# Kernel optimization log

Measured on AMD Instinct MI355X. Metric: run time of the kernel, lower is better.

Reference implementation:

```python
import math
import jax, jax.numpy as jnp
from jax import lax

D_MODEL = 1024
BATCH = 2
SEQ = 16384
DEPTH = 4

N_MIXERS = 4
EPS = 1e-6
CONV_WIDTH = 1024
CONV_K = 3
FOX_HEADS = 8
FOX_HEAD_DIM = 128
FOX_WIDTH = FOX_HEADS * FOX_HEAD_DIM
Q_BLOCK = 128
GDN_HEADS = 8
GDN_HEAD_DIM = 128
GDN_WIDTH = GDN_HEADS * GDN_HEAD_DIM
GDN_CONV_K = 4
GDN_CHUNK = 64
SWA_HEADS = 16
SWA_KV_HEADS = 4
SWA_GROUP = SWA_HEADS // SWA_KV_HEADS
SWA_HEAD_DIM = 64
SWA_WIDTH = SWA_HEADS * SWA_HEAD_DIM
SWA_KV_WIDTH = SWA_KV_HEADS * SWA_HEAD_DIM
WINDOW = 128
ROPE_THETA = 10000.0

N_CONV_LAYERS = (DEPTH + 3) // 4
N_FOX_LAYERS = (DEPTH + 2) // 4
N_GDN_LAYERS = (DEPTH + 1) // 4
N_SWA_LAYERS = DEPTH // 4


def rms_norm(x, w):
    x32 = x.astype(jnp.float32)
    y = x32 * lax.rsqrt(jnp.mean(x32 * x32, axis=-1, keepdims=True) + EPS)
    return (y * w.astype(jnp.float32)).astype(x.dtype)


def causal_conv(u, w):
    K = w.shape[0]
    S = u.shape[1]
    up = jnp.pad(u, ((0, 0), (K - 1, 0), (0, 0)))
    out = up[:, 0:S] * w[0]
    for k in range(1, K):
        out = out + up[:, k:k + S] * w[k]
    return out


def rope(x, positions):
    d = x.shape[-1]
    half = d // 2
    inv_freq = ROPE_THETA ** (-jnp.arange(half, dtype=jnp.float32) / half)
    ang = positions.astype(jnp.float32)[..., None] * inv_freq
    cos = jnp.cos(ang)[:, :, None, :]
    sin = jnp.sin(ang)[:, :, None, :]
    x32 = x.astype(jnp.float32)
    x1, x2 = x32[..., :half], x32[..., half:]
    return jnp.concatenate([x1 * cos - x2 * sin, x2 * cos + x1 * sin], axis=-1).astype(x.dtype)


def conv_mixer(h, w_in, w_conv, w_out):
    proj = h @ w_in
    b_gate, c_gate, v, z = jnp.split(proj, 4, axis=-1)
    y = b_gate * causal_conv(c_gate * v, w_conv)
    return (y * jax.nn.silu(z)) @ w_out


def fox_mixer(h, w_in, b_f, w_out):
    B_, S, _ = h.shape
    H, d = FOX_HEADS, FOX_HEAD_DIM
    proj = h @ w_in
    q, k, v, z, f_logit = jnp.split(proj, [FOX_WIDTH, 2 * FOX_WIDTH, 3 * FOX_WIDTH, 4 * FOX_WIDTH], axis=-1)
    q = q.reshape(B_, S, H, d)
    k = k.reshape(B_, S, H, d)
    v = v.reshape(B_, S, H, d)
    log_f = jax.nn.log_sigmoid((f_logit + b_f).astype(jnp.float32))
    c = jnp.cumsum(log_f, axis=1)
    c_keys = c.transpose(0, 2, 1)
    nblk = S // Q_BLOCK
    q_blocks = q.reshape(B_, nblk, Q_BLOCK, H, d).transpose(1, 0, 2, 3, 4)
    c_blocks = c.reshape(B_, nblk, Q_BLOCK, H).transpose(1, 0, 3, 2)
    scale = 1.0 / math.sqrt(d)
    k_pos = jnp.arange(S)

    def block(args):
        i, q_i, c_i = args
        s = jnp.einsum('bqhd,bkhd->bhqk', q_i, k).astype(jnp.float32) * scale
        decay = c_i[..., :, None] - c_keys[:, :, None, :]
        q_pos = i * Q_BLOCK + jnp.arange(Q_BLOCK)
        mask = k_pos[None, :] <= q_pos[:, None]
        logits = jnp.where(mask, s + decay, -jnp.inf)
        p = jax.nn.softmax(logits, axis=-1)
        return jnp.einsum('bhqk,bkhd->bqhd', p.astype(v.dtype), v)

    o = lax.map(block, (jnp.arange(nblk), q_blocks, c_blocks))
    o = o.transpose(1, 0, 2, 3, 4).reshape(B_, S, FOX_WIDTH)
    return (o * jax.nn.silu(z)) @ w_out


def chunk_gated_delta(q, k, v, g, beta):
    B_, S, H, dk = q.shape
    dv = v.shape[-1]
    C = GDN_CHUNK
    n = S // C
    f32 = jnp.float32

    def chunks(t):
        return t.astype(f32).reshape(B_, n, C, H, -1).transpose(0, 3, 1, 2, 4)

    q, k, v = chunks(q), chunks(k), chunks(v)
    beta = beta.astype(f32).reshape(B_, n, C, H).transpose(0, 3, 1, 2)
    g_cum = jnp.cumsum(g.astype(f32).reshape(B_, n, C, H).transpose(0, 3, 1, 2), axis=-1)
    k_beta = k * beta[..., None]
    v_beta = v * beta[..., None]
    idx = jnp.arange(C)
    causal = idx[:, None] >= idx[None, :]
    strict = idx[:, None] > idx[None, :]
    diff = g_cum[..., :, None] - g_cum[..., None, :]
    decay = jnp.where(causal, jnp.exp(jnp.where(causal, diff, 0.0)), 0.0)
    L = jnp.where(strict, jnp.einsum('bhnid,bhnjd->bhnij', k_beta, k) * decay, 0.0)
    eye = jnp.eye(C, dtype=f32)
    T = lax.linalg.triangular_solve(eye + L, jnp.broadcast_to(eye, L.shape), left_side=True, lower=True, unit_diagonal=True)
    u = T @ v_beta
    w = T @ (k_beta * jnp.exp(g_cum)[..., None])
    qk = jnp.where(causal, jnp.einsum('bhnid,bhnjd->bhnij', q, k) * decay, 0.0)
    g_last = g_cum[..., -1]
    k_dec = k * jnp.exp(g_last[..., None] - g_cum)[..., None]
    q_dec = q * jnp.exp(g_cum)[..., None]

    def to_scan(t):
        return jnp.moveaxis(t, 2, 0)

    def step(state, xs):
        qd, kd, u_c, w_c, qk_c, gl = xs
        v_new = u_c - w_c @ state
        o = qd @ state + qk_c @ v_new
        state = state * jnp.exp(gl)[..., None, None] + jnp.einsum('bhck,bhcv->bhkv', kd, v_new)
        return state, o

    state0 = jnp.zeros((B_, H, dk, dv), f32)
    xs = (to_scan(q_dec), to_scan(k_dec), to_scan(u), to_scan(w), to_scan(qk), to_scan(g_last))
    _, o = lax.scan(step, state0, xs)
    return o.transpose(1, 0, 3, 2, 4).reshape(B_, S, H, dv)


def gdn_mixer(h, w_in, w_conv, a_log, dt_bias, w_onorm, w_out):
    B_, S, _ = h.shape
    H, d = GDN_HEADS, GDN_HEAD_DIM
    proj = h @ w_in
    qkv, z, beta_logit, a_logit = jnp.split(proj, [3 * GDN_WIDTH, 4 * GDN_WIDTH, 4 * GDN_WIDTH + H], axis=-1)
    qkv = jax.nn.silu(causal_conv(qkv, w_conv))
    q, k, v = jnp.split(qkv, 3, axis=-1)
    q = q.reshape(B_, S, H, d).astype(jnp.float32)
    k = k.reshape(B_, S, H, d).astype(jnp.float32)
    v = v.reshape(B_, S, H, d)
    q = q * lax.rsqrt(jnp.sum(q * q, axis=-1, keepdims=True) + EPS) * (1.0 / math.sqrt(d))
    k = k * lax.rsqrt(jnp.sum(k * k, axis=-1, keepdims=True) + EPS)
    beta = jax.nn.sigmoid(beta_logit.astype(jnp.float32))
    g = -jnp.exp(a_log.astype(jnp.float32)) * jax.nn.softplus(a_logit.astype(jnp.float32) + dt_bias.astype(jnp.float32))
    o = chunk_gated_delta(q, k, v, g, beta)
    o = o * lax.rsqrt(jnp.mean(o * o, axis=-1, keepdims=True) + EPS) * w_onorm.astype(jnp.float32)
    o = o.reshape(B_, S, GDN_WIDTH).astype(h.dtype)
    return (o * jax.nn.silu(z)) @ w_out


def swa_mixer(h, positions, w_in, sinks, w_out):
    B_, S, _ = h.shape
    Hk, G, d = SWA_KV_HEADS, SWA_GROUP, SWA_HEAD_DIM
    proj = h @ w_in
    q, k, v, z = jnp.split(proj, [SWA_WIDTH, SWA_WIDTH + SWA_KV_WIDTH, SWA_WIDTH + 2 * SWA_KV_WIDTH], axis=-1)
    q = rope(q.reshape(B_, S, SWA_HEADS, d), positions)
    k = rope(k.reshape(B_, S, Hk, d), positions)
    v = v.reshape(B_, S, Hk, d)
    W = WINDOW
    nblk = S // W
    qb = q.reshape(B_, nblk, W, Hk, G, d)

    def band(t):
        tb = t.reshape(B_, nblk, W, Hk, d)
        prev = jnp.pad(tb, ((0, 0), (1, 0), (0, 0), (0, 0), (0, 0)))[:, :-1]
        return jnp.concatenate([prev, tb], axis=2)

    kk, vv = band(k), band(v)
    s = jnp.einsum('bnqhgd,bnkhd->bnhgqk', qb, kk).astype(jnp.float32) * (1.0 / math.sqrt(d))
    q_idx = jnp.arange(W)[:, None] + W
    k_idx = jnp.arange(2 * W)[None, :]
    rel = q_idx - k_idx
    blk = jnp.arange(nblk)[:, None, None]
    mask = (rel >= 0) & (rel < WINDOW) & (blk * W + k_idx - W >= 0)
    logits = jnp.where(mask[None, :, None, None, :, :], s, -jnp.inf)
    sink = sinks.astype(jnp.float32).reshape(1, 1, Hk, G, 1, 1)
    m = jnp.maximum(jnp.max(logits, axis=-1, keepdims=True), sink)
    e = jnp.exp(logits - m)
    p = e / (jnp.sum(e, axis=-1, keepdims=True) + jnp.exp(sink - m))
    o = jnp.einsum('bnhgqk,bnkhd->bnqhgd', p.astype(vv.dtype), vv).reshape(B_, S, SWA_WIDTH)
    return (o * jax.nn.silu(z)) @ w_out


def setup_inputs(seed: int = 0) -> dict:
    key = jax.random.key(seed)
    ks = jax.random.split(key, 24)
    f32 = jnp.float32
    D = D_MODEL

    def lin(k, shape):
        return jax.random.normal(k, shape, f32) * (shape[-2] ** -0.5)

    x = jax.random.normal(ks[0], (BATCH, SEQ, D), f32)
    offset = jax.random.randint(ks[1], (BATCH, 1), 0, 1024, dtype=jnp.int32)
    positions = offset + jnp.arange(SEQ, dtype=jnp.int32)[None, :]
    norm_w = 1.0 + 0.1 * jax.random.normal(ks[2], (DEPTH, D), f32)
    final_norm_w = 1.0 + 0.1 * jax.random.normal(ks[3], (D,), f32)
    conv_w_in = lin(ks[4], (N_CONV_LAYERS, D, 4 * CONV_WIDTH))
    conv_w_conv = jax.random.normal(ks[5], (N_CONV_LAYERS, CONV_K, CONV_WIDTH), f32) * (CONV_K ** -0.5)
    conv_w_out = lin(ks[6], (N_CONV_LAYERS, CONV_WIDTH, D))
    fox_w_in = lin(ks[7], (N_FOX_LAYERS, D, 4 * FOX_WIDTH + FOX_HEADS))
    fox_b_f = jax.random.uniform(ks[8], (N_FOX_LAYERS, FOX_HEADS), f32, 1.0, 5.0)
    fox_w_out = lin(ks[9], (N_FOX_LAYERS, FOX_WIDTH, D))
    gdn_w_in = lin(ks[10], (N_GDN_LAYERS, D, 4 * GDN_WIDTH + 2 * GDN_HEADS))
    gdn_w_conv = jax.random.normal(ks[11], (N_GDN_LAYERS, GDN_CONV_K, 3 * GDN_WIDTH), f32) * (GDN_CONV_K ** -0.5)
    gdn_a_log = jnp.log(jax.random.uniform(ks[12], (N_GDN_LAYERS, GDN_HEADS), f32, 1.0, 16.0))
    dt = jnp.exp(jax.random.uniform(ks[13], (N_GDN_LAYERS, GDN_HEADS), f32, math.log(1e-3), math.log(1e-1)))
    gdn_dt_bias = dt + jnp.log(-jnp.expm1(-dt))
    gdn_norm_w = 1.0 + 0.1 * jax.random.normal(ks[14], (N_GDN_LAYERS, GDN_HEAD_DIM), f32)
# ... rest of the reference not shown
```

## Files before the change

kernel.hip:

```cpp
#include <hip/hip_runtime.h>
#include <hip/hip_cooperative_groups.h>
#include <cstdio>
#include <cstdint>
namespace cg = cooperative_groups;

#define DI __device__ __forceinline__
#define LAS __attribute__((address_space(3)))
#define GAS __attribute__((address_space(1)))
typedef unsigned short bf16;
typedef unsigned v4u __attribute__((ext_vector_type(4)));
typedef unsigned v2u __attribute__((ext_vector_type(2)));
typedef float f32x4 __attribute__((ext_vector_type(4)));
typedef float f32x16 __attribute__((ext_vector_type(16)));
typedef short bf16x8 __attribute__((ext_vector_type(8)));

constexpr int NBATCH = 2, SEQ = 16384, TT = NBATCH * SEQ, DM = 1024;
constexpr float EPS = 1e-6f;
constexpr int NWAVES = 8, NTHR = 512;
constexpr size_t MiB = 1u << 20;
constexpr size_t WS_W0I = 0, WS_W0O = 8 * MiB, WS_W1I = 10 * MiB, WS_W1O = 18 * MiB, WS_W2I = 20 * MiB, WS_W2O = 28 * MiB, WS_W3I = 30 * MiB, WS_W3O = 35 * MiB;
constexpr size_t WS_LOGF = 38 * MiB;
constexpr size_t WS_CUM = 39 * MiB;
constexpr size_t WS_GL = 40 * MiB;
constexpr size_t WS_HALO = 48 * MiB;
// ... 18 lines not shown
DI float silu_f(float x) { return x / (1.f + __expf(-x)); }
DI float softplus_f(float x) { return fmaxf(x, 0.f) + log1pf(__expf(-fabsf(x))); }
namespace pg8 {
#define PG8_LAS __attribute__((address_space(3)))
typedef unsigned short bf16_t;
typedef short bf16x8 __attribute__((ext_vector_type(8)));
typedef float f32x4 __attribute__((ext_vector_type(4)));
typedef unsigned u32x4 __attribute__((ext_vector_type(4)));
constexpr int BM = 256, BK = 64, HALF = 128, HTB = HALF * BK * 2  , STAGE_BYTES = 8 * HTB, NXCD = 8, WGM = 8;

__host__ __device__ __forceinline__ int lds_byte(int r, int c) { const int st = (r >> 4) * 2 + (c >> 5), rr = r & 15, cc = c & 31, ob = rr * 64 + cc * 2; return st * 1024 + (ob ^ (((ob >> 9) & 1) << 5)); }
__host__ __device__ __forceinline__ void stage_rc(int b, int& R, int& C) { const int st = b / 1024, sb = b % 1024, swz = sb ^ (((sb >> 9) & 1) << 5); R = (st >> 1) * 16 + swz / 64; C = (st & 1) * 32 + (swz % 64) / 2; }
__host__ __device__ __forceinline__ int perm32(int rho) { const int n = rho >> 4, i = rho & 15; return 8 * (i >> 2) + 4 * n + (i & 3); }

struct Unit { int pm, pn; };
struct Gemm { const bf16_t* A; const bf16_t* Bt; int M, N, K; };

struct StaticOrder {
    int nM, nN, nwg, G, c;
    __host__ __device__ void init(int M, int N, int G_, int c_) { nM = M / BM; nN = N / BM; nwg = nM * nN; G = G_; c = c_; }
    __host__ __device__ bool next(int i, Unit& u) const {
        const long L = (long)i * G + c; if (L >= nwg) return false;
        int wgid = (int)L; { const int q = nwg / NXCD, r = nwg % NXCD, xcd = wgid % NXCD, off = wgid / NXCD; wgid = (xcd < r ? xcd * (q + 1) : r * (q + 1) + (xcd - r) * q) + off; }
        const int nig = WGM * nN, gid = wgid / nig, fm = gid * WGM, gsz = (nM - fm) < WGM ? (nM - fm) : WGM;
        u.pm = fm + ((wgid % nig) % gsz); u.pn = (wgid % nig) / gsz; return true;
    }
    __device__ __forceinline__ void a_ready(const Unit&) const {}
    __device__ __forceinline__ void done(const Unit&) const {}
};

__device__ __forceinline__ unsigned cvt_pk_bf16(float lo, float hi) { unsigned r; asm volatile("v_cvt_pk_bf16_f32 %0, %1, %2" : "=v"(r) : "v"(lo), "v"(hi)); return r; }
struct EpiStore {
    static constexpr bool PERM = true, AFTER_DRAIN = false;
    bf16_t* O; int ldc; bf16_t* HALO; float* KP;
    __device__ __forceinline__ void operator()(const f32x4 (&acc)[2][2][4][2], const Unit& u, int wr, int wc, int fr, int fq) const {
        const int row0 = u.pm * BM + wr * 64 + fr; const int col0 = u.pn * BM + wc * 32 + 8 * fq;
#pragma unroll
        for (int ai = 0; ai < 2; ++ai)
#pragma unroll
            for (int m = 0; m < 4; ++m) { const int row = row0 + ai * HALF + m * 16; bf16_t* rowp = O + (size_t)row * ldc + col0;
#pragma unroll
                for (int bj = 0; bj < 2; ++bj) { const f32x4 v0 = acc[ai][bj][m][0], v1 = acc[ai][bj][m][1];
                    u32x4 w; w.x = cvt_pk_bf16(v0[0], v0[1]); w.y = cvt_pk_bf16(v0[2], v0[3]); w.z = cvt_pk_bf16(v1[0], v1[1]); w.w = cvt_pk_bf16(v1[2], v1[3]);
                    *(u32x4*)(rowp + bj * HALF) = w;
                    if (KP != nullptr && (u.pn >> 2) == 1) { float s = 0.f;
#pragma unroll
                        for (int i = 0; i < 4; ++i) { const unsigned ww = (i == 0) ? w.x : (i == 1 ? w.y : (i == 2 ? w.z : w.w));
                            const float lo = __builtin_bit_cast(float, ww << 16), hi = __builtin_bit_cast(float, ww & 0xffff0000u); s += lo * lo + hi * hi; }
                        s += __shfl_xor(s, 16); s += __shfl_xor(s, 32);
                        if (fq == 0) KP[((size_t)row * 8 + 2 * (u.pn - 4) + bj) * 4 + wc] = s; }
                    if (HALO != nullptr && m == 3 && fr >= 13 && (col0 + bj * HALF) < 3072)
                        *(u32x4*)(HALO + ((size_t)(row >> 6) * 3 + (fr - 13)) * 3072 + col0 + bj * HALF) = w;
                } }
    }
};
template <bool RB, bool OB, bool PSUM = false>
struct EpiRes {
    static constexpr bool PERM = true, AFTER_DRAIN = false;
    const void* R; void* O; float* PS;
    __device__ __forceinline__ void operator()(const f32x4 (&acc)[2][2][4][2], const Unit& u, int wr, int wc, int fr, int fq) const {
        const int row0 = u.pm * BM + wr * 64 + fr; const int col0 = u.pn * BM + wc * 32 + 8 * fq;
#pragma unroll
        for (int ai = 0; ai < 2; ++ai)
#pragma unroll
            for (int m = 0; m < 4; ++m) { const size_t off = (size_t)(row0 + ai * HALF + m * 16) * 1024 + col0; float ssq = 0.f;
#pragma unroll
                for (int bj = 0; bj < 2; ++bj) {
                    f32x4 r0, r1;
                    if constexpr (RB) { const u32x4 w = *(const u32x4*)((const bf16_t*)R + off + bj * HALF);
                        r0 = (f32x4){__builtin_bit_cast(float, w.x << 16), __builtin_bit_cast(float, w.x & 0xffff0000u), __builtin_bit_cast(float, w.y << 16), __builtin_bit_cast(float, w.y & 0xffff0000u)};
                        r1 = (f32x4){__builtin_bit_cast(float, w.z << 16), __builtin_bit_cast(float, w.z & 0xffff0000u), __builtin_bit_cast(float, w.w << 16), __builtin_bit_cast(float, w.w & 0xffff0000u)}; }
                    else { r0 = *(const f32x4*)((const float*)R + off + bj * HALF); r1 = *(const f32x4*)((const float*)R + off + bj * HALF + 4); }
                    const f32x4 v0 = r0 + acc[ai][bj][m][0], v1 = r1 + acc[ai][bj][m][1];
                    if constexpr (OB) { u32x4 w; w.x = cvt_pk_bf16(v0[0], v0[1]); w.y = cvt_pk_bf16(v0[2], v0[3]); w.z = cvt_pk_bf16(v1[0], v1[1]); w.w = cvt_pk_bf16(v1[2], v1[3]);
                        *(u32x4*)((bf16_t*)O + off + bj * HALF) = w;
                        if constexpr (PSUM) {
#pragma unroll
                            for (int i = 0; i < 4; ++i) { const unsigned ww = (i == 0) ? w.x : (i == 1 ? w.y : (i == 2 ? w.z : w.w));
                                const float lo = __builtin_bit_cast(float, ww << 16), hi = __builtin_bit_cast(float, ww & 0xffff0000u); ssq += lo * lo + hi * hi; } } }
                    else { *(f32x4*)((float*)O + off + bj * HALF) = v0; *(f32x4*)((float*)O + off + bj * HALF + 4) = v1; }
                }
                if constexpr (PSUM) { ssq += __shfl_xor(ssq, 16); ssq += __shfl_xor(ssq, 32);
                    if (fq == 0) PS[(size_t)(row0 + ai * HALF + m * 16) * 16 + u.pn * 4 + wc] = ssq; } }
// ... 429 lines not shown
        float y[4];
#pragma unroll
        for (int e = 0; e < 4; ++e) y[e] = b[e] * (w0[e] * cm2[e] + w1[e] * cm1[e] + w2[e] * cv[e]) * silu_f(z[e]);
        v2u o; o.x = pk2(y[0], y[1]); o.y = pk2(y[2], y[3]);
        *(v2u*)(Y + ((size_t)g * 64 + r) * 1024 + ch0) = o;
    }
}
DI int crow32(int i, int hi) { return (i & 3) + 8 * (i >> 2) + 4 * hi; }
DI int perm16(int p) { return (p & 3) | ((p & 4) << 1) | ((p & 8) >> 1); }
#define MFMA32(a, b, c) __builtin_amdgcn_mfma_f32_32x32x16_bf16((a), (b), (c), 0, 0, 0)
#define MFMA16(a, b, c) __builtin_amdgcn_mfma_f32_16x16x32_bf16((a), (b), (c), 0, 0, 0)

DI void fox_cumsum(const float* LOGF, float* CUM, int bh, LAS unsigned char* lds, int tid) {
    LAS double* tot = (LAS double*)lds;
    const int b = bh >> 3, h = bh & 7;
    const float* src = LOGF + ((size_t)b * SEQ + 32 * tid) * 8 + h;
    float v[32]; double s = 0.0;
#pragma unroll
    for (int i = 0; i < 32; ++i) { v[i] = src[i * 8]; s += (double)v[i]; }
    double inc = s;
    const int ln = tid & 63, wv = tid >> 6;
#pragma unroll
    for (int o = 1; o < 64; o <<= 1) { const double t = __shfl_up(inc, o); if (ln >= o) inc += t; }
    if (ln == 63) tot[wv] = inc;
    __syncthreads();
    double pre = inc - s;
    for (int i = 0; i < wv; ++i) pre += tot[i];
    float* dst = CUM + (size_t)bh * SEQ + 32 * tid;
#pragma unroll
    for (int i = 0; i < 32; ++i) { pre += (double)v[i]; dst[i] = (float)pre; }
    __syncthreads();
}

DI void fox_norms_phase(const float* KP, float* NRMT, int gw, int NGW, int lane) {
    for (int it = gw; it < 16 * 256; it += NGW) {
        const int bh = it >> 8, tl = it & 255, b = bh >> 3, h = bh & 7;
        const size_t row = (size_t)b * SEQ + 64 * tl + lane;
        const f32x4 p = *(const f32x4*)(KP + (row * 8 + h) * 4);
        float mk = (p[0] + p[1]) + (p[2] + p[3]);
#pragma unroll
        for (int o = 1; o < 64; o <<= 1) mk = fmaxf(mk, __shfl_xor(mk, o));
        if (lane == 0) NRMT[(size_t)it * 2 + 1] = mk;
    }
}

constexpr int FX_KB = 64 * 272, FX_VB = 64 * 320;
typedef short v4i16_t __attribute__((ext_vector_type(4)));
DI v4i16_t fx_vtr(const LAS unsigned char* p) { return __builtin_amdgcn_ds_read_tr16_b64_v4i16((LAS v4i16_t*)p); }
DI void fox_attn_phase(const bf16* PROJ, const float* CUM, bf16* Y, const float* NRMT, unsigned* QCTR, LAS unsigned char* lds, int bid, int G, int tid, int wave, int lane) {
    LAS unsigned char* Kb = lds; LAS unsigned char* Vb = lds + 2 * FX_KB; LAS float* Bs = (LAS float*)(lds + 2 * FX_KB + 2 * FX_VB);
    const int r = lane & 31, hi = lane >> 5;
    const float SQD = 11.313708498984761f;
    const float c2 = 0.08838834764831845f * 1.4426950408889634f;
    LAS unsigned* Qs = (LAS unsigned*)(lds + 2 * FX_KB + 2 * FX_VB + 512);
    LAS float* Mq = (LAS float*)(lds + 2 * FX_KB + 2 * FX_VB + 704);
    LAS float* Ms = (LAS float*)(lds + 2 * FX_KB + 2 * FX_VB + 576);
    for (;;) {
        if (tid == 0) Qs[0] = atomicAdd(QCTR, 1u);
        __syncthreads();
        const int e = (int)Qs[0];
        __syncthreads();
        if (e >= 1024) break;
        {
            const int bh = e & 15, qb = 63 - (e >> 4), b = bh >> 3, h = bh & 7;
            const int q0 = qb * 256, ntiles = 4 * (qb + 1);
            const float cref = CUM[(size_t)bh * SEQ + q0];
            const int qmin = q0 + 32 * wave;
            bf16x8 Qf[8];
            { const bf16* qp = PROJ + ((size_t)b * SEQ + qmin + r) * 4096 + h * 128 + 8 * hi;
#pragma unroll
              for (int ks = 0; ks < 8; ++ks) Qf[ks] = *(const bf16x8*)(qp + 16 * ks); }
            { float qn = 0.f;
#pragma unroll
              for (int ks = 0; ks < 8; ++ks) { const v4u w = __builtin_bit_cast(v4u, Qf[ks]);
// ... 190 lines not shown
        { const int isq = wave >> 2, m = wave & 3, r16 = lane & 15, q = lane >> 4;
          LAS bf16* As = isq ? QB : KB;
          bf16x8 af[4];
#pragma unroll
          for (int s = 0; s < 4; ++s) af[s] = *(const LAS bf16x8*)(As + (16 * m + r16) * 136 + 32 * s + 8 * q);
#pragma unroll
          for (int nt = 0; nt < 4; ++nt) { f32x4 acc = (f32x4){0.f, 0.f, 0.f, 0.f};
#pragma unroll
              for (int s = 0; s < 4; ++s) { const bf16x8 bfr = *(const LAS bf16x8*)(KB + (16 * nt + r16) * 136 + 32 * s + 8 * q); acc = MFMA16(af[s], bfr, acc); }
#pragma unroll
              for (int jj = 0; jj < 4; ++jj) { const int i = 16 * m + 4 * q + jj, j = 16 * nt + r16;
                  const float dec = __expf(fminf(gcS[i] - gcS[j], 0.f));
                  if (!isq) Lm[i * 65 + j] = (i > j) ? acc[jj] * btS[i] * dec : 0.f;
                  else QKm[i * 65 + j] = (i >= j) ? acc[jj] * dec : 0.f; } }
        }
        __syncthreads();
        const float gl = gcS[63];
        if (wave == 0) {
            const int blk = lane >> 4, col = lane & 15; const LAS float* Lb = Lm + (16 * blk) * 65 + 16 * blk;
            float t[16];
#pragma unroll
            for (int r = 0; r < 16; ++r) { float a = (r == col) ? 1.f : 0.f;
#pragma unroll
                for (int x = 0; x < r; ++x) a -= Lb[r * 65 + x] * t[x];
                t[r] = a; }
#pragma unroll
            for (int r = 0; r < 16; ++r) Tm[(16 * blk + r) * 65 + 16 * blk + col] = t[r];
        } else {
#pragma unroll 1
            for (int p0 = tid - 64; p0 < 4608; p0 += 448) {
                const int sect = p0 >> 10, p = p0 & 1023, l = p & 63, f = p >> 6, q = l >> 4, r16 = l & 15;
                v4u o;
                bf16* dst;
                if (sect < 2) {
                    const int m = f >> 2, s = f & 3, i = 16 * m + r16, c0 = 32 * s + 4 * q;
                    LAS bf16* src = (sect == 0 ? QB : KB) + i * 136 + c0;
                    const v2u x0 = *(const LAS v2u*)src, x1 = *(const LAS v2u*)(src + 16);
                    const float eg = __expf(gcS[i]); const float sc = (sect == 0) ? eg : -btS[i] * eg;
                    o.x = pk2(bflo(x0.x) * sc, bfhi(x0.x) * sc); o.y = pk2(bflo(x0.y) * sc, bfhi(x0.y) * sc);
                    o.z = pk2(bflo(x1.x) * sc, bfhi(x1.x) * sc); o.w = pk2(bflo(x1.y) * sc, bfhi(x1.y) * sc);
                    dst = PROJ + (t0 + (p >> 4)) * 4096 + (sect == 0 ? 0 : 1024) + h * 128 + (p & 15) * 8;
                } else if (sect == 2) {
                    const int w = p >> 7, ll = (p & 127) >> 1, half = p & 1; float y[8];
#pragma unroll
                    for (int jj = 0; jj < 8; ++jj) { const int m = half * 2 + (jj >> 2), rowi = 16 * m + 4 * (ll >> 4) + (jj & 3);
                        y[jj] = bf2f(VBt[rowi * 136 + 16 * w + (ll & 15)]) * btS[rowi]; }
                    o.x = pk2(y[0], y[1]); o.y = pk2(y[2], y[3]); o.z = pk2(y[4], y[5]); o.w = pk2(y[6], y[7]);
                    dst = PROJ + (t0 + (p >> 4)) * 4096 + 2048 + h * 128 + (p & 15) * 8;
                } else if (sect == 3) {
                    const int m8 = f >> 1, s = f & 1, dk = 16 * m8 + r16; float y[8];
#pragma unroll
                    for (int jj = 0; jj < 8; ++jj) { const int i = kperm(s, q, jj); y[jj] = bf2f(KB[i * 136 + dk]) * __expf(gl - gcS[i]); }
                    o.x = pk2(y[0], y[1]); o.y = pk2(y[2], y[3]); o.z = pk2(y[4], y[5]); o.w = pk2(y[6], y[7]);
                    dst = (bf16*)(EX + (size_t)it * 32768 + p * 16);
                } else {
                    const int m = f >> 1, s = f & 1, i = 16 * m + r16; float y[8];
#pragma unroll
                    for (int jj = 0; jj < 8; ++jj) y[jj] = QKm[i * 65 + kperm(s, q, jj)];
                    o.x = pk2(y[0], y[1]); o.y = pk2(y[2], y[3]); o.z = pk2(y[4], y[5]); o.w = pk2(y[6], y[7]);
                    dst = (bf16*)(EX + (size_t)it * 32768 + 24576 + p * 16);
                }
                if (DRY) { dst = DRYBUF + (size_t)(it & 255) * 40960 + p0 * 8; *(v4u*)dst = o; } else st16_wt(dst, o);
            }
        }
        __syncthreads();
#pragma unroll 1
        for (int d = 1; d <= 3; ++d) {
            const int nel = (4 - d) * 256;
            for (int e = tid; e < nel; e += NTHR) { const int bj = e >> 8, r = (e >> 4) & 15, c = e & 15, bi = bj + d;
                const LAS float* Lr = Lm + (16 * bi + r) * 65; const LAS float* Tc = Tm + 16 * bj + c; float a = 0.f;
#pragma unroll 16
                for (int y = 16 * bj; y < 16 * bi; ++y) a += Lr[y] * Tc[y * 65];
                Mt[(16 * bi + r) * 65 + 16 * bj + c] = a; }
            __syncthreads();
            for (int e = tid; e < nel; e += NTHR) { const int bj = e >> 8, r = (e >> 4) & 15, c = e & 15, bi = bj + d;
                const LAS float* Dr = Tm + (16 * bi + r) * 65 + 16 * bi; const LAS float* Mc = Mt + (16 * bi) * 65 + 16 * bj + c; float a = 0.f;
#pragma unroll
                for (int x = 0; x < 16; ++x) a += Dr[x] * Mc[x * 65];
                Tm[(16 * bi + r) * 65 + 16 * bj + c] = -a; }
            __syncthreads();
        }
        { const int p = tid, l = p & 63, f = p >> 6, q = l >> 4, r16 = l & 15, m = f >> 1, s = f & 1, i = 16 * m + r16; float y[8];
#pragma unroll
          for (int jj = 0; jj < 8; ++jj) y[jj] = Tm[i * 65 + kperm(s, q, jj)];
          v4u o; o.x = pk2(y[0], y[1]); o.y = pk2(y[2], y[3]); o.z = pk2(y[4], y[5]); o.w = pk2(y[6], y[7]);
          if (DRY) *(v4u*)(DRYBUF + (size_t)(it & 255) * 40960 + 36864 + p * 8) = o; else st16_wt(EX + (size_t)it * 32768 + 16384 + p * 16, o);
          if (tid == 0 && !DRY) __hip_atomic_store(GL + it, __expf(gl), __ATOMIC_RELAXED, __HIP_MEMORY_SCOPE_AGENT); }
        asm volatile("s_waitcnt vmcnt(0)" ::: "memory");
        __syncthreads();
        if (tid == 0 && !DRY) __hip_atomic_store(FLAG + it, 1u, __ATOMIC_RELAXED, __HIP_MEMORY_SCOPE_AGENT);
    }
}

constexpr int GS_BUF = 69632;
DI void gdn_scan_phase(const bf16* PROJ, const unsigned char* EX, const float* GL, const unsigned* FLAG, bf16* ORAW, LAS unsigned char* lds, int bid, int tid, int wave, int lane) {
    if (bid >= 64) return;
    const int bh = bid >> 2, sub = bid & 3, b = bh >> 3, h = bh & 7, q = lane >> 4, r16 = lane & 15;
    LAS unsigned char* OB = lds + 2 * GS_BUF;
    LAS float* GLs = (LAS float*)(lds + 2 * GS_BUF + 8192);
    if (wave >= 2) {
        const int g = (wave - 2) >> 1, i = tid & 127, rowi = i >> 4, pc = i & 15;
        v4u R0[12], R1[12], R2[12]; float G0, G1, G2;
#define GS_LD(R_, G_, n_) do { G_ = GL[bh * 256 + (n_)]; const size_t t0_ = (size_t)b * SEQ + 64 * (n_); const unsigned char* ex_ = EX + (size_t)(bh * 256 + (n_)) * 32768; \
        _Pragma("unroll") for (int u = 0; u < 12; ++u) { int k = g + 3 * u; k = k < 34 ? k : 33; \
            const unsigned char* base_; size_t stride_; \
            if (k < 8) { base_ = (const unsigned char*)(PROJ + (t0_ + 8 * k) * 4096 + 1024 + h * 128); stride_ = 8192; } \
            else if (k < 16) { base_ = (const unsigned char*)(PROJ + (t0_ + 8 * (k - 8)) * 4096 + h * 128); stride_ = 8192; } \
            else if (k < 32) { base_ = ex_ + (size_t)(k - 16) * 2048; stride_ = 256; } \
            else { base_ = (const unsigned char*)(PROJ + (t0_ + 8 * (2 * sub + (k - 32))) * 4096 + 2048 + h * 128); stride_ = 8192; } \
            R_[u] = *(const v4u*)(base_ + (size_t)rowi * stride_ + pc * 16); } } while (0)
#define GS_ST(R_, G_, n_, buf_) do { if (g == 0 && i == 0) GLs[(n_)] = G_; _Pragma("unroll") for (int u = 0; u < 12; ++u) { const int k = g + 3 * u; if (k < 34) *(LAS v4u*)((buf_) + k * 2048 + i * 16) = R_[u]; } } while (0)
#define GS_OUT(n_) do { if (g == 2) { const size_t t0_ = (size_t)b * SEQ + 64 * (n_); \
        _Pragma("unroll") for (int u = 0; u < 2; ++u) { const int p = i + 128 * u, row = p >> 2, c = p & 3; \
            const v4u v = *(const LAS v4u*)(OB + ((n_) & 1) * 4096 + row * 64 + c * 16); \
            *(v4u*)(ORAW + (t0_ + row) * 1024 + h * 128 + 32 * sub + 8 * c) = v; } } } while (0)
        __syncthreads();
        GS_LD(R0, G0, 0); GS_LD(R1, G1, 1); GS_LD(R2, G2, 2);
        GS_ST(R0, G0, 0, lds);
        __syncthreads();
#define GS_STEP(n_, Rst_, Gst_, Rld_, Gld_) do { if ((n_) < 256) { if ((n_) + 3 < 256) GS_LD(Rld_, Gld_, (n_) + 3); if ((n_) >= 1) GS_OUT((n_) - 1); \
            if ((n_) + 1 < 256) GS_ST(Rst_, Gst_, (n_) + 1, lds + (((n_) + 1) & 1) * GS_BUF); __syncthreads(); } } while (0)
#pragma unroll 1
        for (int n = 0; n < 258; n += 3) {
            GS_STEP(n, R1, G1, R0, G0);
            GS_STEP(n + 1, R2, G2, R1, G1);
            GS_STEP(n + 2, R0, G0, R2, G2);
        }
        GS_OUT(255);
#undef GS_LD
#undef GS_ST
#undef GS_OUT
#undef GS_STEP
        return;
    }
    f32x4 S[8];
#pragma unroll
    for (int i = 0; i < 8; ++i) S[i] = (f32x4){0.f, 0.f, 0.f, 0.f};
    const unsigned* fl = FLAG + bh * 256;
#define GS_POLL(c_) do { unsigned sp_ = 0; while (__builtin_amdgcn_readfirstlane(__hip_atomic_load(fl + (c_), __ATOMIC_RELAXED, __HIP_MEMORY_SCOPE_AGENT)) == 0u) { __builtin_amdgcn_s_sleep(2); if (++sp_ > (1u << 22)) break; } } while (0)
    if (wave == 0) { GS_POLL(0); GS_POLL(1); GS_POLL(2); GS_POLL(3); __builtin_amdgcn_fence(__ATOMIC_ACQUIRE, "agent"); asm volatile("s_waitcnt vmcnt(0)" ::: "memory"); }
    __syncthreads();
    __syncthreads();
#pragma unroll 1
    for (int n = 0; n < 256; ++n) {
        LAS unsigned char* buf = lds + (n & 1) * GS_BUF;
        const float egl = GLs[n];
        unsigned fnext = 1u;
        if (wave == 0 && n + 4 < 256) fnext = __hip_atomic_load(fl + n + 4, __ATOMIC_RELAXED, __HIP_MEMORY_SCOPE_AGENT);
        f32x4 rhs[4];
        { const v4u vb0 = *(const LAS v4u*)(buf + 65536 + wave * 2048 + lane * 32), vb1 = *(const LAS v4u*)(buf + 65536 + wave * 2048 + lane * 32 + 16);
          rhs[0] = (f32x4){bflo(vb0.x), bfhi(vb0.x), bflo(vb0.y), bfhi(vb0.y)}; rhs[1] = (f32x4){bflo(vb0.z), bfhi(vb0.z), bflo(vb0.w), bfhi(vb0.w)};
          rhs[2] = (f32x4){bflo(vb1.x), bfhi(vb1.x), bflo(vb1.y), bfhi(vb1.y)}; rhs[3] = (f32x4){bflo(vb1.z), bfhi(vb1.z), bflo(vb1.w), bfhi(vb1.w)}; }
        bf16x8 Sb[4];
#pragma unroll
        for (int s = 0; s < 4; ++s) Sb[s] = pack_acc2(S[2 * s], S[2 * s + 1]);
#pragma unroll
        for (int s = 0; s < 4; ++s)
#pragma unroll
            for (int m = 0; m < 4; ++m) { const bf16x8 a = *(const LAS bf16x8*)(buf + (m * 4 + s) * 1024 + lane * 16); rhs[m] = MFMA16(a, Sb[s], rhs[m]); }
        __builtin_amdgcn_sched_barrier(0);
        bf16x8 Rb[2];
#pragma unroll
        for (int s = 0; s < 2; ++s) Rb[s] = pack_acc2(rhs[2 * s], rhs[2 * s + 1]);
        f32x4 vn[4];
#pragma unroll
        for (int m = 0; m < 4; ++m) vn[m] = (f32x4){0.f, 0.f, 0.f, 0.f};
#pragma unroll
        for (int s = 0; s < 2; ++s)
#pragma unroll
            for (int m = 0; m < 4; ++m) { const bf16x8 a = *(const LAS bf16x8*)(buf + 49152 + (m * 2 + s) * 1024 + lane * 16); vn[m] = MFMA16(a, Rb[s], vn[m]); }
        __builtin_amdgcn_sched_barrier(0);
        bf16x8 Vb[2];
#pragma unroll
        for (int s = 0; s < 2; ++s) Vb[s] = pack_acc2(vn[2 * s], vn[2 * s + 1]);
#pragma unroll
        for (int m8 = 0; m8 < 8; ++m8) S[m8] = S[m8] * egl;
#pragma unroll
        for (int s = 0; s < 2; ++s)
#pragma unroll
            for (int m8 = 0; m8 < 8; ++m8) { const bf16x8 a = *(const LAS bf16x8*)(buf + 32768 + (m8 * 2 + s) * 1024 + lane * 16); S[m8] = MFMA16(a, Vb[s], S[m8]); }
        __builtin_amdgcn_sched_barrier(0);
        f32x4 o[4];
#pragma unroll
        for (int m = 0; m < 4; ++m) o[m] = (f32x4){0.f, 0.f, 0.f, 0.f};
#pragma unroll
        for (int s = 0; s < 4; ++s)
#pragma unroll
            for (int m = 0; m < 4; ++m) { const bf16x8 a = *(const LAS bf16x8*)(buf + 16384 + (m * 4 + s) * 1024 + lane * 16); o[m] = MFMA16(a, Sb[s], o[m]); }
#pragma unroll
        for (int s = 0; s < 2; ++s)
#pragma unroll
            for (int m = 0; m < 4; ++m) { const bf16x8 a = *(const LAS bf16x8*)(buf + 57344 + (m * 2 + s) * 1024 + lane * 16); o[m] = MFMA16(a, Vb[s], o[m]); }
        __builtin_amdgcn_sched_barrier(0);
        { LAS bf16* ob = (LAS bf16*)(OB + (n & 1) * 4096);
#pragma unroll
          for (int m = 0; m < 4; ++m)
#pragma unroll
              for (int j = 0; j < 4; ++j) ob[(16 * m + 4 * q + j) * 32 + 16 * wave + r16] = (bf16)f2bf(o[m][j]); }
        if (wave == 0 && n + 4 < 256) { if (__builtin_amdgcn_readfirstlane(fnext) == 0u) GS_POLL(n + 4);
            __builtin_amdgcn_fence(__ATOMIC_ACQUIRE, "agent"); asm volatile("s_waitcnt vmcnt(0)" ::: "memory"); }
        __syncthreads();
    }
#undef GS_POLL
}

DI void gdn_onorm_phase(bf16* OY, const bf16* PROJ, const float* wn, float* ROPE, const int* pos, int gw, int NGW, int lane) {
    constexpr int NR = 4;
    for (int row = gw; row < TT; row += NGW) {
        if (lane < 32) { const float inv = powf(10000.f, -(float)lane * (1.f / 32.f)); const float ang = (float)pos[row] * inv; float sn, cs; sincosf(ang, &sn, &cs);
            ROPE[(size_t)row * 64 + lane] = cs; ROPE[(size_t)row * 64 + 32 + lane] = sn; } }
    float wv[16];
#pragma unroll
    for (int e = 0; e < 16; ++e) wv[e] = wn[16 * (lane & 7) + e];
    for (int row0 = gw * NR; row0 < TT; row0 += NGW * NR) {
        v4u o0[NR], o1[NR], z0[NR], z1[NR];
#pragma unroll
        for (int rr = 0; rr < NR; ++rr) { const bf16* op = OY + (size_t)(row0 + rr) * 1024 + 16 * lane; const bf16* zp = PROJ + (size_t)(row0 + rr) * 4096 + 3072 + 16 * lane;
            o0[rr] = *(const v4u*)op; o1[rr] = *(const v4u*)(op + 8); z0[rr] = *(const v4u*)zp; z1[rr] = *(const v4u*)(zp + 8); }
#pragma unroll
        for (int rr = 0; rr < NR; ++rr) {
            bf16* op = OY + (size_t)(row0 + rr) * 1024 + 16 * lane;
            float ov[16], zv[16];
#pragma unroll
            for (int e = 0; e < 4; ++e) { ov[2 * e] = bflo(o0[rr][e]); ov[2 * e + 1] = bfhi(o0[rr][e]); ov[8 + 2 * e] = bflo(o1[rr][e]); ov[8 + 2 * e + 1] = bfhi(o1[rr][e]);
                zv[2 * e] = bflo(z0[rr][e]); zv[2 * e + 1] = bfhi(z0[rr][e]); zv[8 + 2 * e] = bflo(z1[rr][e]); zv[8 + 2 * e + 1] = bfhi(z1[rr][e]); }
// ... 147 lines not shown
    unsigned* CTL = (unsigned*)(ws + WS_GL + 65536);
    if (bid == 0 && tid < 128) CTL[tid] = 0u;
    unsigned* FLAGS = (unsigned*)(ws + WS_GL + 131072);
    for (int i = gtid; i < 4096; i += NG) FLAGS[i] = 0u;
    unsigned* XBW = (unsigned*)(ws + WS_GL + 262144);
    volatile LAS unsigned* xst = (volatile LAS unsigned*)(lds + LDS_BYTES - 16);
    if (bid == 0) for (int i = tid; i < XCD_BAR_WORDS; i += NTHR) XBW[i] = 0u;
    if (tid < 2) xst[tid] = 0u;
    p0_prologue(P, lds, gw, NGW, wave, lane);
#ifdef DBL_P0
    p0_prologue(P, lds, gw, NGW, wave, lane);
#endif
    norm_phase<0>(x_in, norm_w, HY, nullptr, nullptr, 0, nullptr, nullptr, nullptr, nullptr, nullptr, nullptr, lds, gw, NGW, tid, lane);
    grid.sync();
    RELAUNDER();
    const XcdBarrier xbar = xcd_barrier_post(XBW, xst);
    if (LAYER_MASK & 1) {
        bf16* Y0 = (bf16*)(ws + WS_EX); float* CVH = (float*)(ws + WS_PROJ); float* BND = (float*)(ws + WS_PROJ + 8 * MiB);
        { pg8::Gemm g{HY, (const bf16*)(ws + WS_W0I), TT, 4096, 1024}; pg8::StaticOrder S; S.init(TT, 4096, G, bid);
          pg8::EpiConvGate E{Y0, P.in[5], CVH, BND};
          pg8::gemm_phase<pg8::EpiConvGate, pg8::StaticOrder, true, true>(lds, g, S, E); }
        GSYNC();
        convfix_phase(CVH, BND, P.in[5], Y0, gtid, NG);
        GSYNC();
        { pg8::Gemm g{Y0, (const bf16*)(ws + WS_W0O), TT, 1024, 1024}; pg8::StaticOrder S; S.init(TT, 1024, G, bid);
          pg8::EpiRes<false, true> E{x_in, XB, nullptr};
          pg8::gemm_phase<pg8::EpiRes<false, true>, pg8::StaticOrder, true, true>(lds, g, S, E);
        }
    } else {
        for (size_t i = gtid; i < (size_t)TT * DM / 4; i += NG) { const f32x4 v = ((const f32x4*)x_in)[i]; v2u o; o.x = pk2(v.x, v.y); o.y = pk2(v.z, v.w); ((v2u*)XB)[i] = o; }
    }
    GSYNC();
    if (LAYER_MASK & 2) {
        float* LOGF = (float*)(ws + WS_LOGF); float* CUM = (float*)(ws + WS_CUM); float* KPF = (float*)(ws + WS_GL + MiB);
        norm_phase<1, true>((const float*)XB, norm_w + 1024, HY, nullptr, P.in[7], 4104, LOGF, nullptr, P.in[8], nullptr, nullptr, nullptr, lds, gw, NGW, tid, lane);
        GSYNC();
        if (bid < 16) fox_cumsum(LOGF, CUM, bid, lds, tid);
        { pg8::Gemm g{HY, (const bf16*)(ws + WS_W1I), TT, 4096, 1024}; pg8::StaticOrder S; S.init(TT, 4096, G, bid);
          pg8::EpiStore E{PROJ, 4096, nullptr, KPF};
          pg8::gemm_phase<pg8::EpiStore, pg8::StaticOrder, true, true>(lds, g, S, E); }
        GSYNC();
        fox_norms_phase(KPF, (float*)(CTL + 1024), gw, NGW, lane);
        GSYNC();
        fox_attn_phase(PROJ, CUM, HY, (const float*)(CTL + 1024), CTL + 64, lds, bid, G, tid, wave, lane);
#ifdef DBL_FOX
        fox_attn_phase(PROJ, CUM, HY, (const float*)(CTL + 1024), CTL + 65, lds, bid, G, tid, wave, lane);
#endif
        GSYNC();
        { pg8::Gemm g{HY, (const bf16*)(ws + WS_W1O), TT, 1024, 1024}; pg8::StaticOrder S; S.init(TT, 1024, G, bid);
          pg8::EpiRes<true, true> E{XB, XB, nullptr};
          pg8::gemm_phase<pg8::EpiRes<true, true>, pg8::StaticOrder, true, true>(lds, g, S, E); }
        GSYNC();
    }
    if (LAYER_MASK & 4) {
        float* BETA = (float*)(ws + WS_LOGF); float* GG = (float*)(ws + WS_CUM); float* GL = (float*)(ws + WS_GL); bf16* HALO = (bf16*)(ws + WS_HALO);
        norm_phase<2, true>((const float*)XB, norm_w + 2048, HY, nullptr, P.in[10], 4112, BETA, GG, P.in[12], P.in[13], nullptr, nullptr, lds, gw, NGW, tid, lane);
#ifdef DBL_NORM2
        norm_phase<2, true>((const float*)XB, norm_w + 2048, HY, nullptr, P.in[10], 4112, BETA, GG, P.in[12], P.in[13], nullptr, nullptr, lds, gw, NGW, tid, lane);
#endif
        GSYNC();
        { pg8::Gemm g{HY, (const bf16*)(ws + WS_W2I), TT, 4096, 1024}; pg8::StaticOrder S; S.init(TT, 4096, G, bid);
          pg8::EpiStore E{PROJ, 4096, HALO, nullptr};
          pg8::gemm_phase<pg8::EpiStore, pg8::StaticOrder, true, true>(lds, g, S, E); }
        GSYNC();
        if (bid >= 64) gdn_prep_phase<false>(PROJ, HY, HALO, P.in[11], BETA, GG, ws + WS_EX, GL, FLAGS, lds, bid, G, 64, tid, wave, lane);
        else gdn_scan_phase(PROJ, ws + WS_EX, GL, FLAGS, HY, lds, bid, tid, wave, lane);
        GSYNC();
        gdn_onorm_phase(HY, PROJ, P.in[14], (float*)(ws + WS_EX), positions, gw, NGW, lane);
        GSYNC();
        { pg8::Gemm g{HY, (const bf16*)(ws + WS_W2O), TT, 1024, 1024}; pg8::StaticOrder S; S.init(TT, 1024, G, bid);
          pg8::EpiRes<true, true, true> E{XB, XB3, (float*)(ws + WS_LOGF)};
          pg8::gemm_phase<pg8::EpiRes<true, true, true>, pg8::StaticOrder, true, true>(lds, g, S, E); }
        GSYNC();
    }
    if (LAYER_MASK & 8) {
        float* ROPE = (float*)(ws + WS_EX);
        { pg8::Gemm g{XB3, (const bf16*)(ws + WS_W3I), TT, 2560, 1024}; pg8::StaticOrder S; S.init(TT, 2560, G, bid);
          pg8::EpiStoreScaled E{PROJ, 2560, (const float*)(ws + WS_LOGF)};
          pg8::gemm_phase<pg8::EpiStoreScaled, pg8::StaticOrder, true, true>(lds, g, S, E); }
        GSYNC();
        swa_phase(PROJ, ROPE, P.in[17], HY, lds, bid, G, tid, wave, lane);
#ifdef DBL_SWA
        swa_phase(PROJ, ROPE, P.in[17], HY, lds, bid, G, tid, wave, lane);
#endif
        GSYNC();
        { pg8::Gemm g{HY, (const bf16*)(ws + WS_W3O), TT, 1024, 1024}; pg8::StaticOrder S; S.init(TT, 1024, G, bid);
          pg8::EpiRes<true, false> E{XB3, X, nullptr};
          pg8::gemm_phase<pg8::EpiRes<true, false>, pg8::StaticOrder, true, true>(lds, g, S, E); }
        GSYNC();
    }
#ifdef DBL_SYNC
    for (int i = 0; i < 10; ++i) GSYNC();
#endif
#ifdef DBL_FINAL
    norm_phase<0>(X, fnorm_w, HY, nullptr, nullptr, 0, nullptr, nullptr, nullptr, nullptr, nullptr, nullptr, lds, gw, NGW, tid, lane);
// ... 24 lines not shown
```

Measured before the change: 2.569 ms.

## Compute FoX key norms from projections and slim GDN prep-to-scan transfer

The FoX key-norm partial sums are no longer produced in the input-projection GEMM epilogue; the norms phase now recomputes them directly from the bf16 K columns of PROJ. In the GatedDeltaNet path, the prep phase stops writing pre-scaled K copies and a transposed K tile. It writes raw K plus two small per-row scale vectors, and the scan applies those scales after its MFMAs and reads K transposed from LDS with ds_read_tr. This cuts the global traffic and LDS footprint of the scan's per-chunk loads, from 12 to 9 vector loads per thread and a smaller LDS buffer. In exchange it adds extra vector multiplies, strided LDS reads in the scan's serial critical path, and a re-read of K in the norms phase.

```diff
diff --git a/kernel.hip b/kernel.hip
--- a/kernel.hip
+++ b/kernel.hip
@@ -74,7 +74,7 @@
 __device__ __forceinline__ unsigned cvt_pk_bf16(float lo, float hi) { unsigned r; asm volatile("v_cvt_pk_bf16_f32 %0, %1, %2" : "=v"(r) : "v"(lo), "v"(hi)); return r; }
 struct EpiStore {
     static constexpr bool PERM = true, AFTER_DRAIN = false;
-    bf16_t* O; int ldc; bf16_t* HALO; float* KP;
+    bf16_t* O; int ldc; bf16_t* HALO;
     __device__ __forceinline__ void operator()(const f32x4 (&acc)[2][2][4][2], const Unit& u, int wr, int wc, int fr, int fq) const {
         const int row0 = u.pm * BM + wr * 64 + fr; const int col0 = u.pn * BM + wc * 32 + 8 * fq;
 #pragma unroll
@@ -85,12 +85,6 @@
                 for (int bj = 0; bj < 2; ++bj) { const f32x4 v0 = acc[ai][bj][m][0], v1 = acc[ai][bj][m][1];
                     u32x4 w; w.x = cvt_pk_bf16(v0[0], v0[1]); w.y = cvt_pk_bf16(v0[2], v0[3]); w.z = cvt_pk_bf16(v1[0], v1[1]); w.w = cvt_pk_bf16(v1[2], v1[3]);
                     *(u32x4*)(rowp + bj * HALF) = w;
-                    if (KP != nullptr && (u.pn >> 2) == 1) { float s = 0.f;
-#pragma unroll
-                        for (int i = 0; i < 4; ++i) { const unsigned ww = (i == 0) ? w.x : (i == 1 ? w.y : (i == 2 ? w.z : w.w));
-                            const float lo = __builtin_bit_cast(float, ww << 16), hi = __builtin_bit_cast(float, ww & 0xffff0000u); s += lo * lo + hi * hi; }
-                        s += __shfl_xor(s, 16); s += __shfl_xor(s, 32);
-                        if (fq == 0) KP[((size_t)row * 8 + 2 * (u.pn - 4) + bj) * 4 + wc] = s; }
                     if (HALO != nullptr && m == 3 && fr >= 13 && (col0 + bj * HALF) < 3072)
                         *(u32x4*)(HALO + ((size_t)(row >> 6) * 3 + (fr - 13)) * 3072 + col0 + bj * HALF) = w;
                 } }
@@ -586,14 +580,24 @@
     __syncthreads();
 }
 
-DI void fox_norms_phase(const float* KP, float* NRMT, int gw, int NGW, int lane) {
+DI void fox_norms_phase(const bf16* PROJ, float* NRMT, int gw, int NGW, int lane) {
     for (int it = gw; it < 16 * 256; it += NGW) {
         const int bh = it >> 8, tl = it & 255, b = bh >> 3, h = bh & 7;
-        const size_t row = (size_t)b * SEQ + 64 * tl + lane;
-        const f32x4 p = *(const f32x4*)(KP + (row * 8 + h) * 4);
-        float mk = (p[0] + p[1]) + (p[2] + p[3]);
-#pragma unroll
-        for (int o = 1; o < 64; o <<= 1) mk = fmaxf(mk, __shfl_xor(mk, o));
+        const size_t r0 = (size_t)b * SEQ + 64 * tl;
+        float mk = 0.f;
+#pragma unroll
+        for (int rr = 0; rr < 8; ++rr) {
+            const int row = 8 * rr + (lane >> 3), seg = lane & 7; const bf16* qp = PROJ + (r0 + row) * 4096 + h * 128 + 16 * seg;
+            const v4u b0 = *(const v4u*)(qp + 1024), b1 = *(const v4u*)(qp + 1032);
+            float sk = 0.f;
+#pragma unroll
+            for (int e = 0; e < 4; ++e) sk += bflo(b0[e]) * bflo(b0[e]) + bfhi(b0[e]) * bfhi(b0[e]) + bflo(b1[e]) * bflo(b1[e]) + bfhi(b1[e]) * bfhi(b1[e]);
+#pragma unroll
+            for (int o = 1; o < 8; o <<= 1) sk += __shfl_xor(sk, o);
+            mk = fmaxf(mk, sk);
+        }
+#pragma unroll
+        for (int o = 8; o < 64; o <<= 1) mk = fmaxf(mk, __shfl_xor(mk, o));
         if (lane == 0) NRMT[(size_t)it * 2 + 1] = mk;
     }
 }
@@ -850,14 +854,17 @@
                 const int sect = p0 >> 10, p = p0 & 1023, l = p & 63, f = p >> 6, q = l >> 4, r16 = l & 15;
                 v4u o;
                 bf16* dst;
-                if (sect < 2) {
+                if (sect == 0) {
                     const int m = f >> 2, s = f & 3, i = 16 * m + r16, c0 = 32 * s + 4 * q;
-                    LAS bf16* src = (sect == 0 ? QB : KB) + i * 136 + c0;
+                    LAS bf16* src = QB + i * 136 + c0;
                     const v2u x0 = *(const LAS v2u*)src, x1 = *(const LAS v2u*)(src + 16);
-                    const float eg = __expf(gcS[i]); const float sc = (sect == 0) ? eg : -btS[i] * eg;
+                    const float sc = __expf(gcS[i]);
                     o.x = pk2(bflo(x0.x) * sc, bfhi(x0.x) * sc); o.y = pk2(bflo(x0.y) * sc, bfhi(x0.y) * sc);
                     o.z = pk2(bflo(x1.x) * sc, bfhi(x1.x) * sc); o.w = pk2(bflo(x1.y) * sc, bfhi(x1.y) * sc);
-                    dst = PROJ + (t0 + (p >> 4)) * 4096 + (sect == 0 ? 0 : 1024) + h * 128 + (p & 15) * 8;
+                    dst = PROJ + (t0 + (p >> 4)) * 4096 + h * 128 + (p & 15) * 8;
+                } else if (sect == 1) {
+                    o = *(const LAS v4u*)(KB + (p >> 4) * 136 + (p & 15) * 8);
+                    dst = PROJ + (t0 + (p >> 4)) * 4096 + 1024 + h * 128 + (p & 15) * 8;
                 } else if (sect == 2) {
                     const int w = p >> 7, ll = (p & 127) >> 1, half = p & 1; float y[8];
 #pragma unroll
@@ -866,10 +873,11 @@
                     o.x = pk2(y[0], y[1]); o.y = pk2(y[2], y[3]); o.z = pk2(y[4], y[5]); o.w = pk2(y[6], y[7]);
                     dst = PROJ + (t0 + (p >> 4)) * 4096 + 2048 + h * 128 + (p & 15) * 8;
                 } else if (sect == 3) {
-                    const int m8 = f >> 1, s = f & 1, dk = 16 * m8 + r16; float y[8];
-#pragma unroll
-                    for (int jj = 0; jj < 8; ++jj) { const int i = kperm(s, q, jj); y[jj] = bf2f(KB[i * 136 + dk]) * __expf(gl - gcS[i]); }
-                    o.x = pk2(y[0], y[1]); o.y = pk2(y[2], y[3]); o.z = pk2(y[4], y[5]); o.w = pk2(y[6], y[7]);
+                    if (p >= 32) continue;
+                    float y[4];
+#pragma unroll
+                    for (int jj = 0; jj < 4; ++jj) { const int i = 4 * (p & 15) + jj; y[jj] = (p < 16) ? -btS[i] * __expf(gcS[i]) : __expf(gl - gcS[i]); }
+                    o.x = __builtin_bit_cast(unsigned, y[0]); o.y = __builtin_bit_cast(unsigned, y[1]); o.z = __builtin_bit_cast(unsigned, y[2]); o.w = __builtin_bit_cast(unsigned, y[3]);
                     dst = (bf16*)(EX + (size_t)it * 32768 + p * 16);
                 } else {
                     const int m = f >> 1, s = f & 1, i = 16 * m + r16; float y[8];
@@ -910,7 +918,8 @@
     }
 }
 
-constexpr int GS_BUF = 69632;
+constexpr int GS_BUF = 57344;
+constexpr int GS_QA = 18432, GS_SC = 34816, GS_TA = 36864, GS_QK = 45056, GS_VB = 53248;
 DI void gdn_scan_phase(const bf16* PROJ, const unsigned char* EX, const float* GL, const unsigned* FLAG, bf16* ORAW, LAS unsigned char* lds, int bid, int tid, int wave, int lane) {
     if (bid >= 64) return;
     const int bh = bid >> 2, sub = bid & 3, b = bh >> 3, h = bh & 7, q = lane >> 4, r16 = lane & 15;
@@ -918,16 +927,19 @@
     LAS float* GLs = (LAS float*)(lds + 2 * GS_BUF + 8192);
     if (wave >= 2) {
         const int g = (wave - 2) >> 1, i = tid & 127, rowi = i >> 4, pc = i & 15;
-        v4u R0[12], R1[12], R2[12]; float G0, G1, G2;
+        v4u R0[9], R1[9], R2[9]; float G0, G1, G2;
 #define GS_LD(R_, G_, n_) do { G_ = GL[bh * 256 + (n_)]; const size_t t0_ = (size_t)b * SEQ + 64 * (n_); const unsigned char* ex_ = EX + (size_t)(bh * 256 + (n_)) * 32768; \
-        _Pragma("unroll") for (int u = 0; u < 12; ++u) { int k = g + 3 * u; k = k < 34 ? k : 33; \
+        _Pragma("unroll") for (int u = 0; u < 9; ++u) { const int c = g + 3 * u; const int k = c < 17 ? c : c + 7; \
             const unsigned char* base_; size_t stride_; \
             if (k < 8) { base_ = (const unsigned char*)(PROJ + (t0_ + 8 * k) * 4096 + 1024 + h * 128); stride_ = 8192; } \
             else if (k < 16) { base_ = (const unsigned char*)(PROJ + (t0_ + 8 * (k - 8)) * 4096 + h * 128); stride_ = 8192; } \
             else if (k < 32) { base_ = ex_ + (size_t)(k - 16) * 2048; stride_ = 256; } \
             else { base_ = (const unsigned char*)(PROJ + (t0_ + 8 * (2 * sub + (k - 32))) * 4096 + 2048 + h * 128); stride_ = 8192; } \
             R_[u] = *(const v4u*)(base_ + (size_t)rowi * stride_ + pc * 16); } } while (0)
-#define GS_ST(R_, G_, n_, buf_) do { if (g == 0 && i == 0) GLs[(n_)] = G_; _Pragma("unroll") for (int u = 0; u < 12; ++u) { const int k = g + 3 * u; if (k < 34) *(LAS v4u*)((buf_) + k * 2048 + i * 16) = R_[u]; } } while (0)
+#define GS_ST(R_, G_, n_, buf_) do { if (g == 0 && i == 0) GLs[(n_)] = G_; _Pragma("unroll") for (int u = 0; u < 9; ++u) { const int c = g + 3 * u; const int k = c < 17 ? c : c + 7; \
+            int d_; if (k < 8) d_ = (8 * k + rowi) * 288 + pc * 16; else if (k < 16) d_ = GS_QA + (k - 8) * 2048 + i * 16; else if (k == 16) d_ = GS_SC + i * 16; \
+            else if (k < 28) d_ = GS_TA + (k - 24) * 2048 + i * 16; else if (k < 32) d_ = GS_QK + (k - 28) * 2048 + i * 16; else d_ = GS_VB + (k - 32) * 2048 + i * 16; \
+            *(LAS v4u*)((buf_) + d_) = R_[u]; } } while (0)
 #define GS_OUT(n_) do { if (g == 2) { const size_t t0_ = (size_t)b * SEQ + 64 * (n_); \
         _Pragma("unroll") for (int u = 0; u < 2; ++u) { const int p = i + 128 * u, row = p >> 2, c = p & 3; \
             const v4u v = *(const LAS v4u*)(OB + ((n_) & 1) * 4096 + row * 64 + c * 16); \
@@ -966,16 +978,24 @@
         unsigned fnext = 1u;
         if (wave == 0 && n + 4 < 256) fnext = __hip_atomic_load(fl + n + 4, __ATOMIC_RELAXED, __HIP_MEMORY_SCOPE_AGENT);
         f32x4 rhs[4];
-        { const v4u vb0 = *(const LAS v4u*)(buf + 65536 + wave * 2048 + lane * 32), vb1 = *(const LAS v4u*)(buf + 65536 + wave * 2048 + lane * 32 + 16);
+        { const v4u vb0 = *(const LAS v4u*)(buf + GS_VB + wave * 2048 + lane * 32), vb1 = *(const LAS v4u*)(buf + GS_VB + wave * 2048 + lane * 32 + 16);
           rhs[0] = (f32x4){bflo(vb0.x), bfhi(vb0.x), bflo(vb0.y), bfhi(vb0.y)}; rhs[1] = (f32x4){bflo(vb0.z), bfhi(vb0.z), bflo(vb0.w), bfhi(vb0.w)};
           rhs[2] = (f32x4){bflo(vb1.x), bfhi(vb1.x), bflo(vb1.y), bfhi(vb1.y)}; rhs[3] = (f32x4){bflo(vb1.z), bfhi(vb1.z), bflo(vb1.w), bfhi(vb1.w)}; }
         bf16x8 Sb[4];
 #pragma unroll
         for (int s = 0; s < 4; ++s) Sb[s] = pack_acc2(S[2 * s], S[2 * s + 1]);
+        f32x4 tk[4];
+#pragma unroll
+        for (int m = 0; m < 4; ++m) tk[m] = (f32x4){0.f, 0.f, 0.f, 0.f};
 #pragma unroll
         for (int s = 0; s < 4; ++s)
 #pragma unroll
-            for (int m = 0; m < 4; ++m) { const bf16x8 a = *(const LAS bf16x8*)(buf + (m * 4 + s) * 1024 + lane * 16); rhs[m] = MFMA16(a, Sb[s], rhs[m]); }
+            for (int m = 0; m < 4; ++m) { const LAS unsigned char* kp = buf + (16 * m + r16) * 288 + (32 * s + 4 * q) * 2;
+                const v2u lo = *(const LAS v2u*)kp, hi2 = *(const LAS v2u*)(kp + 32);
+                v4u w; w.x = lo.x; w.y = lo.y; w.z = hi2.x; w.w = hi2.y;
+                tk[m] = MFMA16(__builtin_bit_cast(bf16x8, w), Sb[s], tk[m]); }
+#pragma unroll
+        for (int m = 0; m < 4; ++m) { const f32x4 sc1 = *(const LAS f32x4*)(buf + GS_SC + (16 * m + 4 * q) * 4); rhs[m] = rhs[m] + sc1 * tk[m]; }
         __builtin_amdgcn_sched_barrier(0);
         bf16x8 Rb[2];
 #pragma unroll
@@ -986,17 +1006,26 @@
 #pragma unroll
         for (int s = 0; s < 2; ++s)
 #pragma unroll
-            for (int m = 0; m < 4; ++m) { const bf16x8 a = *(const LAS bf16x8*)(buf + 49152 + (m * 2 + s) * 1024 + lane * 16); vn[m] = MFMA16(a, Rb[s], vn[m]); }
+            for (int m = 0; m < 4; ++m) { const bf16x8 a = *(const LAS bf16x8*)(buf + GS_TA + (m * 2 + s) * 1024 + lane * 16); vn[m] = MFMA16(a, Rb[s], vn[m]); }
         __builtin_amdgcn_sched_barrier(0);
         bf16x8 Vb[2];
 #pragma unroll
         for (int s = 0; s < 2; ++s) Vb[s] = pack_acc2(vn[2 * s], vn[2 * s + 1]);
+        bf16x8 Vs[2];
+        { f32x4 vsc[4];
+#pragma unroll
+          for (int m = 0; m < 4; ++m) { const f32x4 sc2 = *(const LAS f32x4*)(buf + GS_SC + 256 + (16 * m + 4 * q) * 4); vsc[m] = vn[m] * sc2; }
+#pragma unroll
+          for (int s = 0; s < 2; ++s) Vs[s] = pack_acc2(vsc[2 * s], vsc[2 * s + 1]); }
 #pragma unroll
         for (int m8 = 0; m8 < 8; ++m8) S[m8] = S[m8] * egl;
 #pragma unroll
         for (int s = 0; s < 2; ++s)
 #pragma unroll
-            for (int m8 = 0; m8 < 8; ++m8) { const bf16x8 a = *(const LAS bf16x8*)(buf + 32768 + (m8 * 2 + s) * 1024 + lane * 16); S[m8] = MFMA16(a, Vb[s], S[m8]); }
+            for (int m8 = 0; m8 < 8; ++m8) {
+                const LAS unsigned char* tp = buf + (32 * s + 4 * q + ((lane & 15) >> 2)) * 288 + 32 * m8 + 8 * (lane & 3);
+                const v4i16_t lo = fx_vtr(tp), hi4 = fx_vtr(tp + 16 * 288);
+                S[m8] = MFMA16(__builtin_shufflevector(lo, hi4, 0, 1, 2, 3, 4, 5, 6, 7), Vs[s], S[m8]); }
         __builtin_amdgcn_sched_barrier(0);
         f32x4 o[4];
 #pragma unroll
@@ -1004,11 +1033,11 @@
 #pragma unroll
         for (int s = 0; s < 4; ++s)
 #pragma unroll
-            for (int m = 0; m < 4; ++m) { const bf16x8 a = *(const LAS bf16x8*)(buf + 16384 + (m * 4 + s) * 1024 + lane * 16); o[m] = MFMA16(a, Sb[s], o[m]); }
+            for (int m = 0; m < 4; ++m) { const bf16x8 a = *(const LAS bf16x8*)(buf + GS_QA + (m * 4 + s) * 1024 + lane * 16); o[m] = MFMA16(a, Sb[s], o[m]); }
 #pragma unroll
         for (int s = 0; s < 2; ++s)
 #pragma unroll
-            for (int m = 0; m < 4; ++m) { const bf16x8 a = *(const LAS bf16x8*)(buf + 57344 + (m * 2 + s) * 1024 + lane * 16); o[m] = MFMA16(a, Vb[s], o[m]); }
+            for (int m = 0; m < 4; ++m) { const bf16x8 a = *(const LAS bf16x8*)(buf + GS_QK + (m * 2 + s) * 1024 + lane * 16); o[m] = MFMA16(a, Vb[s], o[m]); }
         __builtin_amdgcn_sched_barrier(0);
         { LAS bf16* ob = (LAS bf16*)(OB + (n & 1) * 4096);
 #pragma unroll
@@ -1222,15 +1251,18 @@
     }
     GSYNC();
     if (LAYER_MASK & 2) {
-        float* LOGF = (float*)(ws + WS_LOGF); float* CUM = (float*)(ws + WS_CUM); float* KPF = (float*)(ws + WS_GL + MiB);
+        float* LOGF = (float*)(ws + WS_LOGF); float* CUM = (float*)(ws + WS_CUM); bf16* VT = (bf16*)(ws + WS_EX);
         norm_phase<1, true>((const float*)XB, norm_w + 1024, HY, nullptr, P.in[7], 4104, LOGF, nullptr, P.in[8], nullptr, nullptr, nullptr, lds, gw, NGW, tid, lane);
         GSYNC();
         if (bid < 16) fox_cumsum(LOGF, CUM, bid, lds, tid);
         { pg8::Gemm g{HY, (const bf16*)(ws + WS_W1I), TT, 4096, 1024}; pg8::StaticOrder S; S.init(TT, 4096, G, bid);
-          pg8::EpiStore E{PROJ, 4096, nullptr, KPF};
+          pg8::EpiStore E{PROJ, 4096, nullptr};
           pg8::gemm_phase<pg8::EpiStore, pg8::StaticOrder, true, true>(lds, g, S, E); }
         GSYNC();
-        fox_norms_phase(KPF, (float*)(CTL + 1024), gw, NGW, lane);
+        fox_norms_phase(PROJ, (float*)(CTL + 1024), gw, NGW, lane);
+#ifdef DBL_VTRANS
+        fox_norms_phase(PROJ, (float*)(CTL + 1024), gw, NGW, lane);
+#endif
         GSYNC();
         fox_attn_phase(PROJ, CUM, HY, (const float*)(CTL + 1024), CTL + 64, lds, bid, G, tid, wave, lane);
 #ifdef DBL_FOX
@@ -1250,7 +1282,7 @@
 #endif
         GSYNC();
         { pg8::Gemm g{HY, (const bf16*)(ws + WS_W2I), TT, 4096, 1024}; pg8::StaticOrder S; S.init(TT, 4096, G, bid);
-          pg8::EpiStore E{PROJ, 4096, HALO, nullptr};
+          pg8::EpiStore E{PROJ, 4096, HALO};
           pg8::gemm_phase<pg8::EpiStore, pg8::StaticOrder, true, true>(lds, g, S, E); }
         GSYNC();
         if (bid >= 64) gdn_prep_phase<false>(PROJ, HY, HALO, P.in[11], BETA, GG, ws + WS_EX, GL, FLAGS, lds, bid, G, 64, tid, wave, lane);
```

Measured after the change: 2.559 ms. No clear change (-0.4%).
